# Performance work log

Measured on AMD Instinct MI355X. Metric: run time of the kernel, lower is better.

The kernel has to match this reference:

```python
import jax
import jax.numpy as jnp
from jax import lax

D_MODEL = 1024
BATCH = 2
SEQ = 8192
DEPTH = 2

GRID_W = 64
CTX_LEN = 256
HEAD_DIM = 64
A_Q_HEADS = 12
A_KV_HEADS = 4
B_GROUPS = 4
B_GROUP_DIM = 64
C_CHANNELS = 512
C_KERNEL = 31
D_HEADS = 8
NA_WIN_ROWS = 8
NA_WIN_COLS = 16
D_FF = 2816
ROPE_THETA = 10000.0
Q_BLOCK = 128
NORM_EPS = 1e-6
N_MOD = 9
FFN_RES_WEIGHT = 0.5

A_Q_W = A_Q_HEADS * HEAD_DIM
A_KV_W = A_KV_HEADS * HEAD_DIM
B_W = B_GROUPS * B_GROUP_DIM
AB_IN = A_Q_W + 2 * A_KV_W + B_W
AB_OUT = A_Q_W + B_W
D_W = D_HEADS * HEAD_DIM
CD_IN = 2 * C_CHANNELS + 3 * D_W
CD_OUT = C_CHANNELS + D_W


def _rmsnorm(x):
    xf = x.astype(jnp.float32)
    return (xf * lax.rsqrt(jnp.mean(xf * xf, axis=-1, keepdims=True) + NORM_EPS)).astype(x.dtype)


def _layernorm(x, w, b):
    xf = x.astype(jnp.float32)
    mu = jnp.mean(xf, axis=-1, keepdims=True)
    var = jnp.mean(jnp.square(xf - mu), axis=-1, keepdims=True)
    return ((xf - mu) * lax.rsqrt(var + NORM_EPS)).astype(x.dtype) * w + b


def _modulate(x, shift, scale):
    return _rmsnorm(x) * (1 + scale) + shift


def _swiglu(h, w_gate, w_up, w_down):
    return (jax.nn.silu(h @ w_gate) * (h @ w_up)) @ w_down


def _macaron_half(x, shift, scale, gate, w_gate, w_up, w_down):
    return x + FFN_RES_WEIGHT * gate * _swiglu(_modulate(x, shift, scale), w_gate, w_up, w_down)


def _rope_2d(x, pos_row, pos_col):
    half = x.shape[-1] // 2
    n_ax = half // 2
    inv = ROPE_THETA ** (-jnp.arange(n_ax, dtype=jnp.float32) / n_ax)
    ang = jnp.concatenate([pos_row[:, None] * inv, pos_col[:, None] * inv], axis=-1)
    cos = jnp.cos(ang)[None, :, None, :].astype(x.dtype)
    sin = jnp.sin(ang)[None, :, None, :].astype(x.dtype)
    x1, x2 = x[..., :half], x[..., half:]
    return jnp.concatenate([x1 * cos - x2 * sin, x2 * cos + x1 * sin], axis=-1)


def _attend(q, k, v):
    bsz, lq, heads, hd = q.shape
    kvh = k.shape[2]
    qg = q.reshape(bsz, lq, kvh, heads // kvh, hd)
    s = jnp.einsum('bqkgd,blkd->bkgql', qg, k).astype(jnp.float32) * (hd ** -0.5)
    p = jax.nn.softmax(s, axis=-1).astype(v.dtype)
    o = jnp.einsum('bkgql,blkd->bqkgd', p, v)
    return o.reshape(bsz, lq, heads * hd)


def _gqa_blocks(q, k_all, v_all):
    bsz, seq, heads, hd = q.shape
    qb = jnp.moveaxis(q.reshape(bsz, seq // Q_BLOCK, Q_BLOCK, heads, hd), 1, 0)
    out = lax.map(lambda qblk: _attend(qblk, k_all, v_all), qb)
    return jnp.moveaxis(out, 0, 1).reshape(bsz, seq, heads * hd)


def _fourier(h):
    bsz, length, _ = h.shape
    hg = h.reshape(bsz, length, B_GROUPS, B_GROUP_DIM).astype(jnp.float32)
    f = jnp.fft.fft2(hg, axes=(1, 3), norm='ortho').real
    return f.reshape(bsz, length, B_W).astype(h.dtype)


def _conv_module(a, g, dw_w, dw_b, ln_w, ln_b):
    u = a * jax.nn.sigmoid(g)
    y = lax.conv_general_dilated(u, dw_w[:, None, :], window_strides=(1,),
                                 padding=[(C_KERNEL // 2, C_KERNEL // 2)],
                                 dimension_numbers=('NWC', 'WIO', 'NWC'),
                                 feature_group_count=u.shape[-1]) + dw_b
    return jax.nn.silu(_layernorm(y, ln_w, ln_b))


def _neighbourhood_attention(q, k, v, kc, vc, rpb):
    bsz, seq, heads, hd = q.shape
    rows = seq // GRID_W
    wr = min(NA_WIN_ROWS, rows)
    wc = NA_WIN_COLS
    qg = q.reshape(bsz, rows, GRID_W, heads, hd)
    kg = k.reshape(bsz, rows, GRID_W, heads, hd)
    vg = v.reshape(bsz, rows, GRID_W, heads, hd)
    col_q = jnp.arange(GRID_W)
    col_idx = jnp.clip(col_q - wc // 2, 0, GRID_W - wc)[:, None] + jnp.arange(wc)[None, :]
    col_off = col_idx - col_q[:, None] + (NA_WIN_COLS - 1)
    scale = hd ** -0.5

    def row_block(r):
        start = jnp.clip(r - wr // 2, 0, rows - wr)
        qr = lax.dynamic_index_in_dim(qg, r, axis=1, keepdims=False)
        kn = lax.dynamic_slice_in_dim(kg, start, wr, axis=1)[:, :, col_idx]
        vn = lax.dynamic_slice_in_dim(vg, start, wr, axis=1)[:, :, col_idx]
        row_off = start + jnp.arange(wr) - r + (NA_WIN_ROWS - 1)
        bias = rpb[:, row_off[None, :, None], col_off[:, None, :]]
        s_nb = (jnp.einsum('bqhd,brqjhd->bhqrj', qr, kn).astype(jnp.float32) * scale
                + bias[None].astype(jnp.float32)).reshape(bsz, heads, GRID_W, wr * wc)
        s_cx = jnp.einsum('bqhd,blhd->bhql', qr, kc).astype(jnp.float32) * scale
        p = jax.nn.softmax(jnp.concatenate([s_nb, s_cx], axis=-1), axis=-1).astype(v.dtype)
        p_nb = p[..., :wr * wc].reshape(bsz, heads, GRID_W, wr, wc)
        p_cx = p[..., wr * wc:]
        return (jnp.einsum('bhqrj,brqjhd->bqhd', p_nb, vn)
                + jnp.einsum('bhql,blhd->bqhd', p_cx, vc))

    out = lax.map(row_block, jnp.arange(rows))
    return jnp.moveaxis(out, 0, 1).reshape(bsz, seq, heads * hd)


def _mixer_ab(hl, hc, w_in, w_out, q_norm, k_norm, with_ctx):
    bsz, seq, _ = hl.shape
    lc = hc.shape[1]
    t = jnp.arange(seq)
    row = (t // GRID_W).astype(jnp.float32)
    col = (t % GRID_W).astype(jnp.float32)
    cuts = [A_Q_W, A_Q_W + A_KV_W, A_Q_W + 2 * A_KV_W]
    q, k, v, f = jnp.split(hl @ w_in, cuts, axis=-1)
    q = _rope_2d(_rmsnorm(q.reshape(bsz, seq, A_Q_HEADS, HEAD_DIM)) * q_norm, row, col)
    k = _rope_2d(_rmsnorm(k.reshape(bsz, seq, A_KV_HEADS, HEAD_DIM)) * k_norm, row, col)
    v = v.reshape(bsz, seq, A_KV_HEADS, HEAD_DIM)
    if with_ctx:
        qc, kc, vc, fc = jnp.split(hc @ w_in, cuts, axis=-1)
    else:
        kc, vc = jnp.split(hc @ w_in[:, A_Q_W:A_Q_W + 2 * A_KV_W], [A_KV_W], axis=-1)
    kc = _rmsnorm(kc.reshape(bsz, lc, A_KV_HEADS, HEAD_DIM)) * k_norm
    vc = vc.reshape(bsz, lc, A_KV_HEADS, HEAD_DIM)
    k_all = jnp.concatenate([kc, k], axis=1)
    v_all = jnp.concatenate([vc, v], axis=1)
    yl = jnp.concatenate([_gqa_blocks(q, k_all, v_all), _fourier(f)], axis=-1) @ w_out
    if not with_ctx:
        return yl, None
    qc = _rmsnorm(qc.reshape(bsz, lc, A_Q_HEADS, HEAD_DIM)) * q_norm
    yc = jnp.concatenate([_attend(qc, kc, vc), _fourier(fc)], axis=-1) @ w_out
    return yl, yc


def _mixer_cd(hl, hc, w_in, w_out, dw_w, dw_b, ln_w, ln_b, rpb, with_ctx):
    bsz, seq, _ = hl.shape
    lc = hc.shape[1]
    cuts = [C_CHANNELS, 2 * C_CHANNELS, 2 * C_CHANNELS + D_W, 2 * C_CHANNELS + 2 * D_W]
    ga, gb, q, k, v = jnp.split(hl @ w_in, cuts, axis=-1)
    if with_ctx:
        gac, gbc, qc, kc, vc = jnp.split(hc @ w_in, cuts, axis=-1)
    else:
        kc, vc = jnp.split(hc @ w_in[:, 2 * C_CHANNELS + D_W:], [D_W], axis=-1)
    kc = kc.reshape(bsz, lc, D_HEADS, HEAD_DIM)
    vc = vc.reshape(bsz, lc, D_HEADS, HEAD_DIM)
    y_conv = _conv_module(ga, gb, dw_w, dw_b, ln_w, ln_b)
    y_na = _neighbourhood_attention(q.reshape(bsz, seq, D_HEADS, HEAD_DIM),
                                    k.reshape(bsz, seq, D_HEADS, HEAD_DIM),
                                    v.reshape(bsz, seq, D_HEADS, HEAD_DIM), kc, vc, rpb)
    yl = jnp.concatenate([y_conv, y_na], axis=-1) @ w_out
    if not with_ctx:
        return yl, None
    yc_conv = _conv_module(gac, gbc, dw_w, dw_b, ln_w, ln_b)
    yc_att = _attend(qc.reshape(bsz, lc, D_HEADS, HEAD_DIM), kc, vc)
    yc = jnp.concatenate([yc_conv, yc_att], axis=-1) @ w_out
    return yl, yc


def setup_inputs(seed: int = 0) -> dict:
    key = jax.random.key(seed)
    ks = jax.random.split(key, 21)
    n_even = (DEPTH + 1) // 2
    n_odd = DEPTH // 2

    def nrm(k, shape, scale):
        return jax.random.normal(k, shape, jnp.float32) * scale

    return {
        'x': nrm(ks[0], (BATCH, SEQ, D_MODEL), 1.0),
        'c': nrm(ks[1], (BATCH, D_MODEL), 1.0),
        'ctx': nrm(ks[2], (BATCH, CTX_LEN, D_MODEL), 1.0),
        'c_ctx': nrm(ks[3], (D_MODEL,), 1.0),
        'w_mod': nrm(ks[4], (DEPTH, D_MODEL, N_MOD * D_MODEL), 0.5 * D_MODEL ** -0.5),
        'b_mod': nrm(ks[5], (DEPTH, N_MOD * D_MODEL), 0.02),
        'ffn_w_gate': nrm(ks[6], (DEPTH, 2, D_MODEL, D_FF), D_MODEL ** -0.5),
        'ffn_w_up': nrm(ks[7], (DEPTH, 2, D_MODEL, D_FF), D_MODEL ** -0.5),
        'ffn_w_down': nrm(ks[8], (DEPTH, 2, D_FF, D_MODEL), D_FF ** -0.5),
        'ab_w_in': nrm(ks[9], (n_even, D_MODEL, AB_IN), D_MODEL ** -0.5),
        'ab_w_out': nrm(ks[10], (n_even, AB_OUT, D_MODEL), AB_OUT ** -0.5),
        'ab_q_norm': 1.0 + nrm(ks[11], (n_even, HEAD_DIM), 0.05),
        'ab_k_norm': 1.0 + nrm(ks[12], (n_even, HEAD_DIM), 0.05),
        'cd_w_in': nrm(ks[13], (n_odd, D_MODEL, CD_IN), D_MODEL ** -0.5),
        'cd_w_out': nrm(ks[14], (n_odd, CD_OUT, D_MODEL), CD_OUT ** -0.5),
        'cd_dw_w': nrm(ks[15], (n_odd, C_KERNEL, C_CHANNELS), C_KERNEL ** -0.5),
        'cd_dw_b': nrm(ks[16], (n_odd, C_CHANNELS), 0.02),
        'cd_ln_w': 1.0 + nrm(ks[17], (n_odd, C_CHANNELS), 0.05),
        'cd_ln_b': nrm(ks[18], (n_odd, C_CHANNELS), 0.02),
        'cd_rpb': nrm(ks[19], (n_odd, D_HEADS, 2 * NA_WIN_ROWS - 1, 2 * NA_WIN_COLS - 1), 0.1),
        'final_norm': 1.0 + nrm(ks[20], (D_MODEL,), 0.05),
    }


def reference(x, c, ctx, c_ctx, w_mod, b_mod, ffn_w_gate, ffn_w_up, ffn_w_down,
              ab_w_in, ab_w_out, ab_q_norm, ab_k_norm,
              cd_w_in, cd_w_out, cd_dw_w, cd_dw_b, cd_ln_w, cd_ln_b, cd_rpb, final_norm):
    bsz = x.shape[0]
    xl, xc = x, ctx
    for layer in range(DEPTH):
        last = layer == DEPTH - 1
        ml = (jax.nn.silu(c) @ w_mod[layer] + b_mod[layer]).reshape(bsz, N_MOD, 1, D_MODEL)
        mc = (jax.nn.silu(c_ctx) @ w_mod[layer] + b_mod[layer]).reshape(N_MOD, D_MODEL)
        xl = _macaron_half(xl, ml[:, 0], ml[:, 1], ml[:, 2],
                           ffn_w_gate[layer, 0], ffn_w_up[layer, 0], ffn_w_down[layer, 0])
        xc = _macaron_half(xc, mc[0], mc[1], mc[2],
                           ffn_w_gate[layer, 0], ffn_w_up[layer, 0], ffn_w_down[layer, 0])
        hl = _modulate(xl, ml[:, 3], ml[:, 4])
        hc = _modulate(xc, mc[3], mc[4])
        i = layer // 2
        if layer % 2 == 0:
            yl, yc = _mixer_ab(hl, hc, ab_w_in[i], ab_w_out[i], ab_q_norm[i], ab_k_norm[i], not last)
        else:
            yl, yc = _mixer_cd(hl, hc, cd_w_in[i], cd_w_out[i], cd_dw_w[i], cd_dw_b[i],
                               cd_ln_w[i], cd_ln_b[i], cd_rpb[i], not last)
        xl = xl + ml[:, 5] * yl
        xl = _macaron_half(xl, ml[:, 6], ml[:, 7], ml[:, 8],
                           ffn_w_gate[layer, 1], ffn_w_up[layer, 1], ffn_w_down[layer, 1])
        if not last:
            xc = xc + mc[5] * yc
            xc = _macaron_half(xc, mc[6], mc[7], mc[8],
                               ffn_w_gate[layer, 1], ffn_w_up[layer, 1], ffn_w_down[layer, 1])
    return _rmsnorm(xl) * final_norm
```

## Files before the change

kernel.hip:

```cpp
#include <hip/hip_runtime.h>
#include <hip/hip_cooperative_groups.h>
#include <cstdio>
namespace cg = cooperative_groups;

#ifndef MK_MULTI
#define MK_MULTI 0
#endif

#define LAS __attribute__((address_space(3)))
typedef unsigned short bf16_t;
typedef short bf16x8 __attribute__((ext_vector_type(8)));
typedef float f32x4 __attribute__((ext_vector_type(4)));
typedef float f32x2 __attribute__((ext_vector_type(2)));
typedef float f32x16 __attribute__((ext_vector_type(16)));
typedef unsigned u32x4 __attribute__((ext_vector_type(4)));
typedef unsigned u32x2 __attribute__((ext_vector_type(2)));

constexpr int TL = 16384, TCX = 512, TT = 16896, DM = 1024, DFF = 2816;
constexpr int SEQ = 8192, CTXL = 256, NKEY = 8448;
constexpr float LOG2E = 1.4426950408889634f;
constexpr float QSCALE = 0.125f * LOG2E;
constexpr int LDS_BYTES = 131072 + 16;

constexpr size_t SZ_W1T = (size_t)5632 * 1024 * 2, SZ_W2T = (size_t)1024 * 2816 * 2;
// ... 441 lines not shown
#pragma unroll
                        for (int j = 0; j < 4; ++j) v[n * 4 + j] = acc[ai][0][m][n][j] * frcp(1.0f + fexp2(-acc[ai][1][m][n][j]));
                    u32x4 w; w.x = cvt_pk_bf16(v[0], v[1]); w.y = cvt_pk_bf16(v[2], v[3]); w.z = cvt_pk_bf16(v[4], v[5]); w.w = cvt_pk_bf16(v[6], v[7]);
                    *(u32x4*)rowp = w;
                }
        }
    }
};

__device__ __forceinline__ void conv_tile(float* tl, const float* src, int ld, int col0, int k0, bf16_t* dst, int K) {
    const int tid = otid();
    { const int r = tid >> 4, c4 = (tid & 15) * 4;
#pragma unroll
      for (int i = 0; i < 2; ++i) { const int kk = r + 32 * i; const f32x4 v = *(const f32x4*)(src + (size_t)(k0 + kk) * ld + col0 + c4);
          tl[kk * 65 + c4 + 0] = v[0]; tl[kk * 65 + c4 + 1] = v[1]; tl[kk * 65 + c4 + 2] = v[2]; tl[kk * 65 + c4 + 3] = v[3]; } }
    __syncthreads();
    { const int nn = tid >> 3, kc = (tid & 7) * 8; float v[8];
#pragma unroll
      for (int j = 0; j < 8; ++j) v[j] = tl[(kc + j) * 65 + nn];
      u32x4 w; w.x = cvt_pk_bf16(v[0], v[1]); w.y = cvt_pk_bf16(v[2], v[3]); w.z = cvt_pk_bf16(v[4], v[5]); w.w = cvt_pk_bf16(v[6], v[7]);
      *(u32x4*)(dst + (size_t)nn * K + kc) = w; }
    __syncthreads();
}

__device__ void transpose_tiles(PP pp, char* lds, int part, int first, int stride, int total) {
    const int tid = otid();
    float* fl = (float*)lds;
    const int wid = __builtin_amdgcn_readfirstlane(tid >> 6), lane = tid & 63;
    float* wl = fl + 3200 + wid * (64 * 33);
    for (int it4 = first; it4 * 4 < total; it4 += stride) {
        int u = it4 * 4 + (wid >> 1); const int nh = wid & 1;
        const bool valid = u < total;
        if (!valid) u = 0;
        int t = u;
        if (part == 11) t = u < 704 ? 5632 + u : (u < 1024 ? 8448 + (u - 704) : 1408 + (u - 1024));
        if (part == 12) t = u < 256 ? 8768 + u : 6336 + (u - 256);
        if (part == 13) t = u < 1408 ? 2816 + u : 7040 + (u - 1408);
        if (part == 14) t = u < 640 ? 9024 + u : 4224 + (u - 640);
        if (part == 15) t = u < 256 ? 9664 + u : 7744 + (u - 256);
        const float* src; int ld, col0, K, ntk; bf16_t* dst; int j; bool perm = false; float wsc = 1.0f;
        if (t < 5632) {
            const int w = t / 1408; t %= 1408; K = 1024; ntk = 16; j = t / ntk;
            const int pn = j >> 2, q = j & 3;
            src = (q < 2 ? pp->in[6] : pp->in[7]) + (size_t)w * 1024 * 2816; ld = 2816; col0 = pn * 128 + (q & 1) * 64;
            wsc = q < 2 ? LOG2E : 1.0f / LOG2E;
            dst = (bf16_t*)(pp->ws + OFF_W1T + w * SZ_W1T);
        } else if (t < 5632 + 2816) {
            t -= 5632; const int w = t / 704; t %= 704; K = 2816; ntk = 44; j = t / ntk;
            src = pp->in[8] + (size_t)w * 2816 * 1024; ld = 1024; col0 = j * 64;
            dst = (bf16_t*)(pp->ws + OFF_W2T + w * SZ_W2T);
        } else if (t < 8448 + 320) {
            t -= 8448; K = 1024; ntk = 16; j = t / ntk; src = pp->in[9]; ld = 1536; col0 = j * 64; dst = (bf16_t*)(pp->ws + OFF_ABIN); perm = true;
        } else if (t < 8768 + 256) {
            t -= 8768; K = 1024; ntk = 16; j = t / ntk; src = pp->in[10]; ld = 1024; col0 = j * 64; dst = (bf16_t*)(pp->ws + OFF_ABOUT);
        } else if (t < 9024 + 640) {
            t -= 9024; K = 1024; ntk = 16; j = t / ntk; src = pp->in[13]; ld = 2560;
            if (j < 16) { const int pn = j >> 2, q = j & 3; col0 = (q < 2 ? 0 : 512) + pn * 128 + (q & 1) * 64; if (q >= 2) wsc = LOG2E;   } else { col0 = j * 64; perm = true; }
            dst = (bf16_t*)(pp->ws + OFF_CDIN);
        } else {
            t -= 9664; K = 1024; ntk = 16; j = t / ntk; src = pp->in[14]; ld = 1024; col0 = j * 64; dst = (bf16_t*)(pp->ws + OFF_CDOUT);
        }
        const int k0 = (t % ntk) * 64;
        int scol = col0 + nh * 32;
        if (perm) { const int C = j * 2 + nh, c8 = C & 7; scol = ((C >> 3) * 8 + (c8 & 3) * 2 + (c8 >> 2)) * 32; }
        const float* sp = src + (size_t)(k0 + (lane >> 3)) * ld + scol + (lane & 7) * 4;
        f32x4 v[8];
#pragma unroll
        for (int i = 0; i < 8; ++i) v[i] = __builtin_nontemporal_load((const f32x4*)(sp + (size_t)(8 * i) * ld));
#pragma unroll
        for (int i = 0; i < 8; ++i) { float* q = wl + (8 * i + (lane >> 3)) * 33 + (lane & 7) * 4; q[0] = v[i][0] * wsc; q[1] = v[i][1] * wsc; q[2] = v[i][2] * wsc; q[3] = v[i][3] * wsc; }
        __syncthreads();
        { const int nn = lane >> 1, kh = (lane & 1) * 32;
          bf16_t* dp = dst + (size_t)(j * 64 + nh * 32 + nn) * K + k0 + kh;
#pragma unroll
          for (int c = 0; c < 4; ++c) { float f[8];
#pragma unroll
              for (int e = 0; e < 8; ++e) f[e] = wl[(kh + c * 8 + e) * 33 + nn];
              u32x4 w; w.x = cvt_pk_bf16(f[0], f[1]); w.y = cvt_pk_bf16(f[2], f[3]); w.z = cvt_pk_bf16(f[4], f[5]); w.w = cvt_pk_bf16(f[6], f[7]);
              if (valid) *(u32x4*)(dp + c * 8) = w; } }
        __syncthreads();
    }
}

__device__ void prep_items(PP pp, char* lds, int lo, int hi, int first, int stride, bool rope_table) {
    const int tid = otid();
    float* fl = (float*)lds;
    for (int i = tid; i < 3072; i += 512) { const float c = i < 2048 ? pp->in[1][i] : pp->in[3][i - 2048]; fl[i] = c / (1.0f + expf(-c)); }
    float* ct = fl + 3072;
    float* st = fl + 3136;
    if (tid < 64) { float s, c; sincospif((float)tid / 32.0f, &s, &c); ct[tid] = c; st[tid] = s; }
    if (rope_table && blockIdx.x == gridDim.x - 1) {
        f32x2* cst = (f32x2*)(pp->ws + OFF_CS);
        for (int i = tid; i < 2048; i += 512) { const int pos = i >> 4, jj = i & 15; const float inv = powf(10000.0f, -(float)jj / 16.0f); const float ang = (float)pos * inv;
            float sn, cn; sincosf(ang, &sn, &cn); cst[i] = (f32x2){cn, sn}; }
    }
    float* red = fl + 3200;
    float* tl = fl + 3200;
    __syncthreads();
    constexpr int N_GEMV = 288, N_Z = 64, N_TR = 9920;
    for (int item = lo + first; item < hi; item += stride) {
        if (item < N_GEMV) {
            const int layer = item / 144, n0 = (item % 144) * 64, cl = tid & 15, ks = tid >> 4;
            const float* W = pp->in[4] + ((size_t)layer * 1024 + ks * 32) * 9216 + n0 + cl * 4;
            float a[3][4];
#pragma unroll
            for (int v = 0; v < 3; ++v)
#pragma unroll
                for (int j = 0; j < 4; ++j) a[v][j] = 0.f;
#pragma unroll 8
            for (int kk = 0; kk < 32; ++kk) {
                const f32x4 w = __builtin_nontemporal_load((const f32x4*)(W + (size_t)kk * 9216));
#pragma unroll
                for (int v = 0; v < 3; ++v) { const float s = fl[v * 1024 + ks * 32 + kk];
#pragma unroll
                    for (int j = 0; j < 4; ++j) a[v][j] += s * w[j]; }
            }
#pragma unroll
            for (int v = 0; v < 3; ++v)
#pragma unroll
                for (int j = 0; j < 4; ++j) red[(ks * 16 + cl) * 12 + v * 4 + j] = a[v][j];
            __syncthreads();
            if (tid < 192) { const int c2 = tid / 12, vj = tid % 12, v = vj >> 2, j = vj & 3; float s = 0.f;
                for (int k2 = 0; k2 < 32; ++k2) s += red[(k2 * 16 + c2) * 12 + vj];
                const int n = n0 + c2 * 4 + j;
                ((float*)(pp->ws + OFF_MOD))[(layer * 3 + v) * 9216 + n] = s + pp->in[5][layer * 9216 + n]; }
            __syncthreads();
        } else if (item < N_GEMV + N_Z) {
            const int zi = item - N_GEMV, g = zi >> 4, k0 = (zi & 15) * 64;
            const float* src = pp->in[9];
            { const int r = tid >> 4, c4 = (tid & 15) * 4;
#pragma unroll
              for (int i = 0; i < 2; ++i) { const int kk = r + 32 * i; const f32x4 v = *(const f32x4*)(src + (size_t)(k0 + kk) * 1536 + 1280 + g * 64 + c4);
                  tl[kk * 65 + c4 + 0] = v[0]; tl[kk * 65 + c4 + 1] = v[1]; tl[kk * 65 + c4 + 2] = v[2]; tl[kk * 65 + c4 + 3] = v[3]; } }
            __syncthreads();
            const int kk = tid & 63, mp0 = tid >> 6;
            bf16_t* dst = (bf16_t*)(pp->ws + OFF_ABIN) + (size_t)(1280 + g * 128) * 1024 + k0 + kk;
            for (int e = 0; e < 16; ++e) {
                const int nl = mp0 * 16 + e, m = nl >> 1, part = nl & 1;
                float s = 0.f;
                for (int c = 0; c < 64; ++c) { const int idx = (m * c) & 63; const float t = part ? -st[idx] : ct[idx]; s += tl[kk * 65 + c] * t; }
                dst[(size_t)nl * 1024] = f2bf(s);
            }
            __syncthreads();
        }
    }
    __syncthreads();
}

__device__ void prep_phase(PP pp, char* lds) {
    constexpr int N_TR = 9920;
    if (gridDim.x == 256) prep_items(pp, lds, 0, 288, blockIdx.x, gridDim.x, true);
    else prep_items(pp, lds, 0, 352, blockIdx.x, gridDim.x, true);
    if (gridDim.x == 256) transpose_tiles(pp, lds, 10, blockIdx.x, gridDim.x, 1408);
    else transpose_tiles(pp, lds, 0, blockIdx.x, gridDim.x, N_TR);
}

__device__ void norm_phase(const float* xlat, const float* xctx, int nrows, const float* modl, int si, int ci, bf16_t* h, int cmode, int nch, float* xs, const float* P) {
    const int tid = otid(), wid = tid >> 6, lane = tid & 63;
    const int nw = gridDim.x * 8;
    const int w0 = blockIdx.x * 8 + wid;
    const int nlat = nrows < TL ? nrows : TL, nctx = nrows - nlat;
    const int npre = (nctx > 0 && (w0 & 3) == 3) ? (nctx - (w0 >> 2) + (nw >> 2) - 1) / (nw >> 2) : 0;
    const int npair = (nlat - w0 + 2 * nw - 1) / (2 * nw);
    for (int itn = 0; itn < npre + (npair > 0 ? npair : 0); ++itn) {
        const bool pre = itn < npre;
        const int r0 = pre ? TL + (w0 >> 2) + itn * (nw >> 2) : w0 + (itn - npre) * 2 * nw;
        const int r1 = r0 + nw; const bool has1 = !pre && r1 < nlat;
        const int rr[2] = {r0, has1 ? r1 : r0};
        f32x4 x[2][4]; float ss[2] = {0.f, 0.f};
#pragma unroll
        for (int q = 0; q < 2; ++q) {
            const int r = rr[q];
            const float* src = r < TL ? xlat + (size_t)r * DM : xctx + (size_t)(r - TL) * DM;
#pragma unroll
            for (int i = 0; i < 4; ++i) x[q][i] = *(const f32x4*)(src + i * 256 + lane * 4);
        }
#pragma unroll
        for (int q = 0; q < 2; ++q) {
            const int r = rr[q];
            if (r >= TL && cmode != 0 && (q == 0 || has1)) {
                if (cmode == 2) {
                    for (int c = 0; c < nch; ++c) {
                        const float* pp = P + ((size_t)c * 512 + (r - TL)) * DM;
#pragma unroll
                        for (int i = 0; i < 4; ++i) x[q][i] += *(const f32x4*)(pp + i * 256 + lane * 4);
                    }
                }
#pragma unroll
                for (int i = 0; i < 4; ++i) *(f32x4*)(xs + (size_t)r * DM + i * 256 + lane * 4) = x[q][i];
            }
#pragma unroll
            for (int i = 0; i < 4; ++i) ss[q] += x[q][i][0] * x[q][i][0] + x[q][i][1] * x[q][i][1] + x[q][i][2] * x[q][i][2] + x[q][i][3] * x[q][i][3];
            ss[q] = wave_sum(ss[q], lane);
        }
#pragma unroll
        for (int q = 0; q < 2; ++q) {
            if (q == 1 && !has1) break;
            const int r = rr[q];
            const int v = r < SEQ ? 0 : (r < TL ? 1 : 2);
            const float* sh = modl + v * 9216 + si * 1024; const float* sc = modl + v * 9216 + ci * 1024;
            const float rs = rsqrtf(ss[q] * (1.0f / 1024.0f) + 1e-6f);
#pragma unroll
            for (int i = 0; i < 4; ++i) {
                const f32x4 s4 = *(const f32x4*)(sc + i * 256 + lane * 4), h4 = *(const f32x4*)(sh + i * 256 + lane * 4);
                const f32x4 y = x[q][i] * rs * (s4 + 1.0f) + h4;
                u32x2 w; w.x = cvt_pk_bf16(y[0], y[1]); w.y = cvt_pk_bf16(y[2], y[3]);
                *(u32x2*)(h + (size_t)r * DM + i * 256 + lane * 4) = w;
            }
        }
    }
}
__device__ void final_phase(const float* xs, const float* fn, float* out) {
    const int tid = otid(), wid = tid >> 6, lane = tid & 63;
    for (int r = blockIdx.x * 8 + wid; r < TL; r += gridDim.x * 8) {
        const float* src = xs + (size_t)r * DM;
        f32x4 x[4]; float ss = 0.f;
#pragma unroll
        for (int i = 0; i < 4; ++i) { x[i] = *(const f32x4*)(src + i * 256 + lane * 4); ss += x[i][0] * x[i][0] + x[i][1] * x[i][1] + x[i][2] * x[i][2] + x[i][3] * x[i][3]; }
        ss = wave_sum(ss, lane);
        const float rs = rsqrtf(ss * (1.0f / 1024.0f) + 1e-6f);
#pragma unroll
        for (int i = 0; i < 4; ++i) { const f32x4 w4 = *(const f32x4*)(fn + i * 256 + lane * 4); *(f32x4*)(out + (size_t)r * DM + i * 256 + lane * 4) = x[i] * rs * w4; }
    }
}

constexpr int AT_STAGE = 9216 + 9216, AT_RPB = 3 * AT_STAGE;
template <bool NOMAX>
__device__ __forceinline__ void attn_item(char* lds, const bf16_t* Qp, const bf16_t* Kp, const bf16_t* VTp, int ldv, int ntiles, bf16_t* Op, int ldo) {
    const int tid = otid(), wid = __builtin_amdgcn_readfirstlane(tid >> 6), lane = tid & 63;
    const int lr = lane & 31, lh = lane >> 5;
    bf16x8 qf[4];
#pragma unroll
    for (int kk = 0; kk < 4; ++kk) qf[kk] = *(const bf16x8*)(Qp + (size_t)(32 * wid + lr) * 64 + 16 * kk + 8 * lh);
    f32x16 o[2];
#pragma unroll
    for (int b = 0; b < 2; ++b)
#pragma unroll
        for (int i = 0; i < 16; ++i) o[b][i] = 0.f;
    float mrun = -1e30f, lrun = 0.f;
    u32x4 kreg, vreg;
    const bf16_t* kgp = Kp + tid * 8; const bf16_t* vgp = VTp + (size_t)(tid >> 3) * ldv + (tid & 7) * 8;
    const int kls = (tid >> 3) * 144 + (tid & 7) * 16, vls = 9216 + (tid >> 3) * 144 + (tid & 7) * 16;
    const int kfo = lr * 144 + lh * 16, vfo = 9216 + lr * 144 + lh * 16;
#define AT_SCHED __builtin_amdgcn_sched_barrier(0)
#define AT_GLOAD(t_) do { kreg = *(const u32x4*)(kgp + (size_t)(t_) * 4096); vreg = *(const u32x4*)(vgp + (t_) * 64); } while (0)
#define AT_LSTORE(s_) do { *(u32x4*)(lds + (s_) * AT_STAGE + kls) = kreg; *(u32x4*)(lds + (s_) * AT_STAGE + vls) = vreg; } while (0)
#define AT_KLOAD(KF, st_, kb_) do { const char* Ks_ = lds + (st_) * AT_STAGE + kfo + (kb_) * 4608; \
        _Pragma("unroll") for (int kk = 0; kk < 4; ++kk) KF[kk] = *(const bf16x8*)(Ks_ + kk * 32); } while (0)
#define AT_QKMMA(S, KF) do { \
        _Pragma("unroll") for (int i = 0; i < 16; ++i) S[i] = 0.f; \
        _Pragma("unroll") for (int kk = 0; kk < 4; ++kk) S = __builtin_amdgcn_mfma_f32_32x32x16_bf16(KF[kk], qf[kk], S, 0, 0, 0); } while (0)
#define AT_VLOAD(VF, st_, kb_) do { const char* Vs_ = lds + (st_) * AT_STAGE + vfo + (kb_) * 64; \
        _Pragma("unroll") for (int sl = 0; sl < 2; ++sl) _Pragma("unroll") for (int db = 0; db < 2; ++db) VF[sl][db] = *(const bf16x8*)(Vs_ + db * 4608 + sl * 32); } while (0)
#define AT_PVMMA(VF, PF) do { \
        _Pragma("unroll") for (int sl = 0; sl < 2; ++sl) _Pragma("unroll") for (int db = 0; db < 2; ++db) \
            o[db] = __builtin_amdgcn_mfma_f32_32x32x16_bf16(VF[sl][db], PF[sl], o[db], 0, 0, 0); } while (0)
#define AT_PACK(PF, S) do { _Pragma("unroll") for (int sl = 0; sl < 2; ++sl) { \
            u32x4 w_; w_.x = cvt_pk_bf16(S[8 * sl + 0], S[8 * sl + 1]); w_.y = cvt_pk_bf16(S[8 * sl + 2], S[8 * sl + 3]); \
            w_.z = cvt_pk_bf16(S[8 * sl + 4], S[8 * sl + 5]); w_.w = cvt_pk_bf16(S[8 * sl + 6], S[8 * sl + 7]); PF[sl] = __builtin_bit_cast(bf16x8, w_); } } while (0)
#define AT_STEP(SC, SN, T, HASN) do { const int t_ = (T); \
        constexpr bool hasn_ = HASN; \
        if (t_ + 2 < ntiles) AT_GLOAD(t_ + 2); \
        bf16x8 kfa_[4], kfb_[4]; bf16x8 vf0_[2][2], vf1_[2][2]; bf16x8 pf0_[2], pf1_[2]; \
        if (hasn_) AT_KLOAD(kfa_, sn, 0); \
        AT_SCHED; \
        if (hasn_) { AT_KLOAD(kfb_, sn, 1); AT_SCHED; AT_QKMMA(SN[0], kfa_); } \
        AT_VLOAD(vf0_, sc, 0); \
        AT_SCHED; \
        if (hasn_) AT_QKMMA(SN[1], kfb_); \
        AT_SCHED; \
        { \
            if constexpr (!NOMAX) { \
            float mx_ = max3f(SC[0][0], SC[1][0], SC[0][1]), my_ = max3f(SC[1][1], SC[0][2], SC[1][2]); \
            _Pragma("unroll") for (int i = 3; i < 15; i += 2) { mx_ = max3f(mx_, SC[0][i], SC[1][i]); my_ = max3f(my_, SC[0][i + 1], SC[1][i + 1]); } \
            mx_ = max3f(mx_, SC[0][15], SC[1][15]); mx_ = fmaxf(mx_, my_); \
            mx_ = fmaxf(mx_, shx32(mx_, lane)); \
            if (__builtin_amdgcn_ballot_w64(mx_ > mrun) != 0ull) { \
                const float mn_ = fmaxf(mrun, mx_); \
                const float alpha_ = fexp2(mrun - mn_); \
                mrun = mn_; \
                lrun *= alpha_; \
                _Pragma("unroll") for (int db = 0; db < 2; ++db) \
                _Pragma("unroll") for (int i = 0; i < 16; ++i) o[db][i] *= alpha_; \
            } \
            _Pragma("unroll") for (int kb = 0; kb < 2; ++kb) \
            _Pragma("unroll") for (int i = 0; i < 16; ++i) SC[kb][i] -= mrun; \
            } \
            float sum0_ = 0.f, sum1_ = 0.f, sum2_ = 0.f, sum3_ = 0.f; \
            _Pragma("unroll") for (int i = 0; i < 16; i += 4) { SC[0][i] = fexp2(SC[0][i]); SC[0][i + 1] = fexp2(SC[0][i + 1]); SC[0][i + 2] = fexp2(SC[0][i + 2]); SC[0][i + 3] = fexp2(SC[0][i + 3]); \
                sum0_ += SC[0][i]; sum1_ += SC[0][i + 1]; sum2_ += SC[0][i + 2]; sum3_ += SC[0][i + 3]; } \
            AT_PACK(pf0_, SC[0]); \
            AT_SCHED; \
            AT_VLOAD(vf1_, sc, 1); \
            AT_PVMMA(vf0_, pf0_); \
            AT_SCHED; \
            _Pragma("unroll") for (int i = 0; i < 16; i += 4) { SC[1][i] = fexp2(SC[1][i]); SC[1][i + 1] = fexp2(SC[1][i + 1]); SC[1][i + 2] = fexp2(SC[1][i + 2]); SC[1][i + 3] = fexp2(SC[1][i + 3]); \
                sum0_ += SC[1][i]; sum1_ += SC[1][i + 1]; sum2_ += SC[1][i + 2]; sum3_ += SC[1][i + 3]; } \
            lrun += (sum0_ + sum1_) + (sum2_ + sum3_); \
            AT_PACK(pf1_, SC[1]); \
            AT_SCHED; \
            AT_PVMMA(vf1_, pf1_); \
        } \
        if (t_ + 2 < ntiles) AT_LSTORE(sp); \
        { const int tmp_ = sc; sc = sn; sn = sp; sp = tmp_; } \
        __syncthreads(); } while (0)
// ... 76 lines not shown
#pragma unroll
                for (int i = 0; i < 16; ++i) s[kb][i] = 0.f;
#pragma unroll
                for (int kk = 0; kk < 4; ++kk) {
                    const bf16x8 kf = *(const bf16x8*)(Ks + (32 * kb + lr) * 144 + (16 * kk + 8 * lh) * 2);
                    s[kb] = __builtin_amdgcn_mfma_f32_32x32x16_bf16(kf, qf[kk], s[kb], 0, 0, 0);
                }
            }
            if (NA && t >= 4) {
                const float* rb = rpbs + 64 + (kr - na_r + 7) * 31 + 15 - na_c + 4 * lh;
#pragma unroll
                for (int kb = 0; kb < 2; ++kb)
#pragma unroll
                    for (int i = 0; i < 16; ++i) s[kb][i] = (s[kb][i] + rb[32 * kb + (i & 3) + 8 * (i >> 2)]) + madd[kb][i];
            }
            if constexpr (NOMAX) {
                float sum = 0.f;
#pragma unroll
                for (int kb = 0; kb < 2; ++kb)
#pragma unroll
                    for (int i = 0; i < 16; ++i) { s[kb][i] = fexp2(s[kb][i]); sum += s[kb][i]; }
                lrun += sum;
            } else {
                float mx = s[0][0];
    #pragma unroll
                for (int i = 1; i < 16; ++i) mx = fmaxf(mx, s[0][i]);
    #pragma unroll
                for (int i = 0; i < 16; ++i) mx = fmaxf(mx, s[1][i]);
                mx = fmaxf(mx, shx32(mx, lane));
                const float mn = fmaxf(mrun, mx), alpha = fexp2(mrun - mn);
                mrun = mn;
                float sum = 0.f;
    #pragma unroll
                for (int kb = 0; kb < 2; ++kb)
    #pragma unroll
                    for (int i = 0; i < 16; ++i) { s[kb][i] = fexp2(s[kb][i] - mn); sum += s[kb][i]; }
                lrun = lrun * alpha + sum;
    #pragma unroll
                for (int db = 0; db < 2; ++db)
    #pragma unroll
                    for (int i = 0; i < 16; ++i) o[db][i] *= alpha;
            }
#pragma unroll
            for (int kb = 0; kb < 2; ++kb)
#pragma unroll
                for (int sl = 0; sl < 2; ++sl) {
                    u32x4 w; w.x = cvt_pk_bf16(s[kb][8 * sl + 0], s[kb][8 * sl + 1]); w.y = cvt_pk_bf16(s[kb][8 * sl + 2], s[kb][8 * sl + 3]);
                    w.z = cvt_pk_bf16(s[kb][8 * sl + 4], s[kb][8 * sl + 5]); w.w = cvt_pk_bf16(s[kb][8 * sl + 6], s[kb][8 * sl + 7]);
                    const bf16x8 pf = __builtin_bit_cast(bf16x8, w);
#pragma unroll
                    for (int db = 0; db < 2; ++db) {
                        const bf16x8 vf = *(const bf16x8*)(Vs + (32 * db + lr) * 144 + (32 * kb + 16 * sl + 8 * lh) * 2);
                        o[db] = __builtin_amdgcn_mfma_f32_32x32x16_bf16(vf, pf, o[db], 0, 0, 0);
                    }
                }
        }
        if (t + 1 < ntiles) AT_LSTORE((t + 1) & 1);
        __syncthreads();
    }
#undef AT_GLOAD
#undef AT_LSTORE
    {
        float l = lrun + shx32(lrun, lane);
        const float inv = 1.0f / l;
        bf16_t* orow = Op + (size_t)(32 * wid + lr) * ldo;
#pragma unroll
        for (int db = 0; db < 2; ++db)
#pragma unroll
            for (int i4 = 0; i4 < 4; ++i4) {
                u32x2 w; w.x = cvt_pk_bf16(o[db][i4 * 4 + 0] * inv, o[db][i4 * 4 + 1] * inv); w.y = cvt_pk_bf16(o[db][i4 * 4 + 2] * inv, o[db][i4 * 4 + 3] * inv);
                *(u32x2*)(orow + 32 * db + 8 * i4 + 4 * lh) = w;
            }
    }
}

__device__ void fft_item(char* lds, const float* Z, int row0, int N, int logN, int col, bf16_t* cat, float scale) {
    const int tid = otid();
    f32x2* x = (f32x2*)lds;
    const f32x2* tw = (const f32x2*)(lds + 65536);
    for (int i = tid; i < N; i += 512) x[i] = *(const f32x2*)(Z + (size_t)(row0 + i) * 512 + col * 2);
    __syncthreads();
    for (int lh = logN - 1; lh >= 0; --lh) {
        const int half = 1 << lh, twsh = 12 - lh;
        for (int j = tid; j < (N >> 1); j += 512) {
            const int pos = j & (half - 1), i0 = ((j >> lh) << (lh + 1)) + pos, i1 = i0 + half;
            const f32x2 a = x[i0], b = x[i1], w = tw[pos << twsh];
            const f32x2 d = a - b;
            x[i0] = a + b;
            x[i1] = (f32x2){d.x * w.x - d.y * w.y, d.x * w.y + d.y * w.x};
        }
        __syncthreads();
    }
    for (int i = tid; i < N; i += 512) { const int k = (int)(__brev((unsigned)i) >> (32 - logN)); cat[(size_t)(row0 + k) * DM + 768 + col] = f2bf(x[i].x * scale); }
    __syncthreads();
}

__device__ void mix_ab_phase(PP pp, char* lds) {
    const int tid = otid(), bid = blockIdx.x;
    char* ws = pp->ws;
    bf16_t* cat = (bf16_t*)(ws + OFF_H);
    const float* Z = (const float*)(ws + A_Z);
    { f32x2* tw = (f32x2*)(lds + 65536);
      for (int j = tid; j < 4096; j += 512) { float s, c; sincospif((float)j / 4096.0f, &s, &c); tw[j] = (f32x2){c, -s}; } }
    __syncthreads();
    for (int ci = bid; ci < 1024; ci += gridDim.x) {
        int idx = ci & 511; const bool isctx = ci >= 512;
        if (gridDim.x == 256) idx = (bid & 7) * 64 + (bid >> 3) * 2 + ((ci >> 8) & 1);
        const int b = idx >> 8, col = idx & 255;
        if (!isctx) fft_item(lds, Z, b * SEQ, SEQ, 13, col, cat, 0.001381067932f  );
        else fft_item(lds, Z, TL + b * CTXL, CTXL, 8, col, cat, 0.0078125f  );
    }
    bool nomax;
    { float mq = 0.f, mk = 0.f;
      for (int i = 0; i < 64; ++i) { mq = fmaxf(mq, fabsf(pp->in[11][i])); mk = fmaxf(mk, fabsf(pp->in[12][i])); }
      const float bound = 64.0f * mq * mk * QSCALE;
      nomax = bound < 64.0f; }
    const bf16_t* Q = (const bf16_t*)(ws + A_Q); const bf16_t* QC = (const bf16_t*)(ws + A_QC);
    const bf16_t* Kall = (const bf16_t*)(ws + A_KALL); const bf16_t* VT = (const bf16_t*)(ws + A_VTALL);
    for (int it = bid; it < 24; it += gridDim.x) {
        const int b = it / 12, h = it % 12, kvh = h / 3;
        if (nomax) attn_item<true>(lds, QC + (size_t)(b * 12 + h) * CTXL * 64, Kall + (size_t)(b * 4 + kvh) * NKEY * 64, VT + (size_t)(b * 4 + kvh) * 64 * NKEY, NKEY, 4,
                  cat + (size_t)(TL + b * CTXL) * DM + h * 64, DM);
        else attn_item<false>(lds, QC + (size_t)(b * 12 + h) * CTXL * 64, Kall + (size_t)(b * 4 + kvh) * NKEY * 64, VT + (size_t)(b * 4 + kvh) * 64 * NKEY, NKEY, 4,
                  cat + (size_t)(TL + b * CTXL) * DM + h * 64, DM);
    }
    for (int e = bid; e < 768; e += gridDim.x) {
        int g, qb, bk;
        if (gridDim.x == 256) {
            bk = bid & 7;
            const int idx = (bid >> 3) * 3 + (e >> 8); g = idx % 3; qb = idx / 3;
        } else { g = e % 3; const int r1 = e / 3; qb = r1 & 31; bk = r1 >> 5; }
        const int b = bk >> 2, kvh = bk & 3, h = kvh * 3 + g;
        if (nomax) attn_item<true>(lds, Q + ((size_t)(b * 12 + h) * SEQ + qb * 256) * 64, Kall + (size_t)bk * NKEY * 64, VT + (size_t)bk * 64 * NKEY, NKEY, 132,
                  cat + (size_t)(b * SEQ + qb * 256) * DM + h * 64, DM);
        else attn_item<false>(lds, Q + ((size_t)(b * 12 + h) * SEQ + qb * 256) * 64, Kall + (size_t)bk * NKEY * 64, VT + (size_t)bk * 64 * NKEY, NKEY, 132,
                  cat + (size_t)(b * SEQ + qb * 256) * DM + h * 64, DM);
    }
}

__device__ void conv_item(PP pp, char* lds, int item) {
    const int tid = otid(), wid = tid >> 6, lane = tid & 63;
    const bf16_t* U = (const bf16_t*)(pp->ws + A_U);
    bf16_t* cat2 = (bf16_t*)(pp->ws + OFF_H);
    bf16_t* ut = (bf16_t*)lds;
    float* yt = (float*)(lds + 63488);
    const int t0 = item * 32, b = t0 >> 13, n0 = t0 & 8191;
    for (int c = tid; c < 62 * 64; c += 512) {
        const int rr = c >> 6, part = c & 63, n = n0 - 15 + rr;
        u32x4 v = (u32x4){0u, 0u, 0u, 0u};
        if (n >= 0 && n < SEQ) v = *(const u32x4*)(U + ((size_t)(b * SEQ + n)) * 512 + part * 8);
        *(u32x4*)(ut + rr * 512 + part * 8) = v;
    }
    float w[31];
#pragma unroll
    for (int j = 0; j < 31; ++j) w[j] = pp->in[15][j * 512 + tid];
    const float bias = pp->in[16][tid];
    __syncthreads();
#pragma unroll 1
    for (int tg = 0; tg < 4; ++tg) {
        float y[8];
#pragma unroll
        for (int t = 0; t < 8; ++t) y[t] = bias;
#pragma unroll
        for (int i = 0; i < 38; ++i) {
            const float uv = bf2f(ut[(tg * 8 + i) * 512 + tid]);
#pragma unroll
            for (int t = 0; t < 8; ++t) { const int j = i - t; if (j >= 0 && j < 31) y[t] += uv * w[j]; }
        }
#pragma unroll
        for (int t = 0; t < 8; ++t) yt[(tg * 8 + t) * 516 + tid] = y[t];
    }
    __syncthreads();
// ... 21 lines not shown
__device__ void mix_cd_phase(PP pp, char* lds) {
    const int tid = otid(), bid = blockIdx.x;
    char* ws = pp->ws;
    for (int it = bid; it < 512; it += gridDim.x) conv_item(pp, lds, it);
    bool nomax;
    { float bm = 0.f;
      for (int i = tid; i < 8 * 527; i += 512) bm = fmaxf(bm, fabsf(pp->in[19][i]));
      bm = fmaxf(bm, shx32(bm, tid & 63)); bm = fmaxf(bm, shx<16>(bm)); bm = fmaxf(bm, shx<8>(bm)); bm = fmaxf(bm, shx<4>(bm)); bm = fmaxf(bm, shx<2>(bm)); bm = fmaxf(bm, shx<1>(bm));
      float* red = (float*)(lds + 130048);
      if ((tid & 63) == 0) red[tid >> 6] = bm;
      __syncthreads();
      float bb = red[0];
      for (int i = 1; i < 8; ++i) bb = fmaxf(bb, red[i]);
      const unsigned* bw = (const unsigned*)(ws + OFF_BAR);
      const float q2 = __uint_as_float(bw[3600]), k2 = __uint_as_float(bw[3664]);
      const float bound = sqrtf(q2) * sqrtf(k2) * QSCALE * 1.02f + bb * LOG2E;
      nomax = bound < 64.0f;
      __syncthreads(); }
    const bf16_t* QN = (const bf16_t*)(ws + A_QN); const bf16_t* Kna = (const bf16_t*)(ws + A_KNA); const bf16_t* VT = (const bf16_t*)(ws + A_VTNA);
    bf16_t* cat2 = (bf16_t*)(ws + OFF_H);
    for (int it = bid; it < 512; it += gridDim.x) {
        int h, rb, b;
        if (gridDim.x == 256) { const int bh = (bid & 7) + 8 * (it >> 8); b = bh >> 3; h = bh & 7; rb = bid >> 3; }
        else { h = it & 7; rb = (it >> 3) & 31; b = it >> 8; }
        const int r0 = rb * 4;
        const int rs0 = min(max(r0 - 4, 0), 120), rs3 = min(max(r0 + 3 - 4, 0), 120);
        const int ntiles = 4 + (rs3 + 8 - rs0);
        float* rpbs = (float*)(lds + AT_RPB);
        for (int i = tid; i < 64 + 527 + 64; i += 512) rpbs[i] = (i >= 64 && i < 64 + 527) ? pp->in[19][h * 527 + i - 64] * LOG2E : 0.f;
        const bf16_t* qp = QN + ((size_t)(b * 8 + h) * SEQ + r0 * 64) * 64; const bf16_t* kp = Kna + (size_t)(b * 8 + h) * NKEY * 64; const bf16_t* vp = VT + (size_t)(b * 8 + h) * 64 * NKEY;
        bf16_t* op = cat2 + (size_t)(b * SEQ + r0 * 64) * DM + 512 + h * 64;
        if (nomax) attn_item_na<true, true>(lds, qp, kp, vp, NKEY, ntiles, rs0, op, DM, r0, rs0);
        else attn_item_na<true, false>(lds, qp, kp, vp, NKEY, ntiles, rs0, op, DM, r0, rs0);
    }
}

constexpr int NSTEPS = 22;
#define ST(op, a0, a1) ((op) | ((a0) << 4) | ((a1) << 8))
#define STN(a0, a1, nch) (1 | ((a0) << 4) | ((a1) << 8) | ((nch) << 12))
__constant__ int STEP_TAB[NSTEPS] = {
    ST(0, 0, 0),
    STN(0, 1, 0), ST(2, 0, 0), ST(3, 0, 2), STN(3, 4, 11), ST(4, 0, 0), ST(6, 0, 0), ST(3, 2, 5), STN(6, 7, 4), ST(2, 1, 0), ST(3, 1, 8),
    STN(0, 1, 11), ST(2, 0, 0), ST(3, 0, 2), STN(3, 4, 11), ST(4, 0, 0), ST(6, 0, 0), ST(3, 2, 5), STN(6, 7, 0), ST(2, 1, 0), ST(3, 1, 8),
    ST(7, 0, 0)};
__global__ void __launch_bounds__(512, 2) fwd_megakernel(Params p, int s0, int s1) {
    extern __shared__ __attribute__((aligned(16))) unsigned char shm[];
    char* lds = (char*)shm;
    volatile LAS unsigned* bst = (volatile LAS unsigned*)((LAS unsigned char*)shm + 131072);
    if (threadIdx.x == 0) { bst[0] = 0u; bst[1] = 0u; bst[2] = 0u; bst[3] = 0u; }
    __syncthreads();
    XcdBarrier gbar;
    { PP pp0 = (PP)__builtin_amdgcn_kernarg_segment_ptr(); gbar = xcd_barrier_post((unsigned*)(pp0->ws + OFF_BAR), bst); }
    if (s1 > 1000) cg::this_grid().sync();
#ifndef DUP_MASK
#define DUP_MASK 0u
#endif
    for (int sidx = s0; sidx < s1 + (int)__builtin_popcount(DUP_MASK); ++sidx) {
        if (sidx > s0) xcd_barrier(gbar);
        int step = sidx;
        if (DUP_MASK != 0u) { int acc = 0; step = 0; for (int q = 0; q < NSTEPS; ++q) { const int reps = 1 + (int)((DUP_MASK >> q) & 1u); if (sidx >= acc && sidx < acc + reps) step = q; acc += reps; } }
        PP pp = (PP)__builtin_amdgcn_kernarg_segment_ptr();
        asm volatile("" : "+s"(pp));
        char* ws = pp->ws;
        float* xs = (float*)(ws + OFF_XS);
        bf16_t* hbuf = (bf16_t*)(ws + OFF_H);
        bf16_t* act = (bf16_t*)(ws + OFF_A);
        const float* mod = (const float*)(ws + OFF_MOD);
        const int layer = step >= 11 ? 1 : 0;
        const float* modl = mod + layer * 3 * 9216;
        const int code = STEP_TAB[step];
        const int op = code & 15, a0 = (code >> 4) & 15, a1 = (code >> 8) & 15, nch = (code >> 12) & 15;
        const bool tail = step >= 17;
        const int Mrows = tail ? TL : TT;
        if (op == 0) prep_phase(pp, lds);
        else if (op == 1) {
            const bool first = step == 1;
            norm_phase(first ? pp->in[0] : xs, first ? pp->in[2] : xs + (size_t)TL * DM, Mrows, modl, a0, a1, hbuf, first ? 1 : (nch ? 2 : 0), nch, xs, (const float*)(ws + OFF_P));
        } else if (op == 2) {
            pg8::Gemm g{hbuf, (const bf16_t*)(ws + OFF_W1T + (size_t)(layer * 2 + a0) * SZ_W1T), Mrows, 5632, 1024};
            pg8::StaticOrder S; S.init(g.M, g.N, g.K, (int)gridDim.x, (int)blockIdx.x, false);
            EpiSwiglu E{act};
            pg8::gemm_phase(( LAS unsigned char*)shm, g, S, E);
            if (gridDim.x == 256 && blockIdx.x >= 172) {
                if (step == 2) { prep_items(pp, lds, 288, 352, (int)blockIdx.x - 172, 84, false); transpose_tiles(pp, lds, 11, (int)blockIdx.x - 172, 84, 2432); }
                if (step == 9) transpose_tiles(pp, lds, 13, (int)blockIdx.x - 172, 84, 2112);
                if (step == 12) transpose_tiles(pp, lds, 14, (int)blockIdx.x - 172, 84, 2048);
            }
        } else if (op == 3) {
            const bool mixout = a0 == 2, first = step == 3;
            const bf16_t* Bw = (const bf16_t*)(ws + (mixout ? (layer == 0 ? OFF_ABOUT : OFF_CDOUT) : OFF_W2T + (size_t)(layer * 2 + a0) * SZ_W2T));
            const pg8::Gemm g{mixout ? hbuf   : act, Bw, Mrows, 1024, mixout ? 1024 : 2816};
            const float* xl = first ? pp->in[0] : xs; const float* xc = first ? pp->in[2] - (size_t)TL * DM : xs;
            const EpiResid E{xl, xc, ws, layer * 3 * 9216 + a1 * 1024, mixout ? 1 : 0};
            pg8::StaticOrder S; S.init(g.M, g.N, g.K, (int)gridDim.x, (int)blockIdx.x, !tail);
            pg8::gemm_phase((LAS unsigned char*)shm, g, S, E);
        } else if (op == 4) {
            const bool l0 = layer == 0;
            pg8::Gemm g{hbuf, (const bf16_t*)(ws + (l0 ? OFF_ABIN : OFF_CDIN)), TT, l0 ? 1792 : 2560, 1024};
            pg8::StaticOrder S; S.init(g.M, g.N, g.K, (int)gridDim.x, (int)blockIdx.x, false);
            const EpiMixIn E{layer, ws, pp->in[11], pp->in[12]};
            pg8::gemm_phase((LAS unsigned char*)shm, g, S, E);
            if (gridDim.x == 256) {
                if (layer == 0 && blockIdx.x >= 206) transpose_tiles(pp, lds, 12, (int)blockIdx.x - 206, 50, 960);
                if (layer == 1 && blockIdx.x >= 148) transpose_tiles(pp, lds, 15, (int)blockIdx.x - 148, 108, 960);
            }
        } else if (op == 6) {
            if (layer == 0) mix_ab_phase(pp, lds); else mix_cd_phase(pp, lds);
        } else {
            final_phase(xs, pp->in[20], pp->out);
        }
    }
}

extern "C" void kernel_launch(void* const* d_in, const int* in_sizes, int n_in, void* d_out, int out_size, void* d_ws, size_t ws_size, hipStream_t stream) {
    static int grid_blocks = 0;
    if (!grid_blocks) {
        int dev = 0, cus = 0, per_cu = 0;
        hipGetDevice(&dev);
        hipDeviceGetAttribute(&cus, hipDeviceAttributeMultiprocessorCount, dev);
        hipFuncSetAttribute((const void*)fwd_megakernel, hipFuncAttributeMaxDynamicSharedMemorySize, LDS_BYTES);
        hipOccupancyMaxActiveBlocksPerMultiprocessor(&per_cu, fwd_megakernel, 512, LDS_BYTES);
        if (per_cu < 1) per_cu = 1;
        grid_blocks = cus * per_cu;
        if (grid_blocks > 256) grid_blocks = 256;
    }
    Params p{};
    for (int i = 0; i < 21; ++i) p.in[i] = (const float*)d_in[i];
    p.out = (float*)d_out; p.ws = (char*)d_ws;
    if (ws_size < WS_NEED) { fprintf(stderr, "workspace too small: %zu < %zu\n", ws_size, (size_t)WS_NEED); }
    hipMemsetAsync((char*)d_ws + OFF_BAR, 0, 16384, stream);
#if MK_MULTI
    for (int s = 0; s < NSTEPS; ++s) { int s0 = s, s1 = s + 1; hipLaunchKernelGGL(fwd_megakernel, dim3(grid_blocks), dim3(512), LDS_BYTES, stream, p, s0, s1); }
#else
    int s0 = 0, s1 = NSTEPS;
    void* args[] = {&p, &s0, &s1};
    hipError_t e = hipLaunchCooperativeKernel((const void*)fwd_megakernel, dim3(grid_blocks), dim3(512), args, LDS_BYTES, stream);
    if (e != hipSuccess) fprintf(stderr, "cooperative launch failed: %s (grid %d)\n", hipGetErrorString(e), grid_blocks);
#endif
}
```

Before: 2.348 ms.

## Move Z-item prep back into prep phase, pair rows in final norm, unroll FFT stages

Prep items for the Fourier-mixing matrix are computed again in the prep phase by all blocks, no longer deferred to idle blocks during the step-2 GEMM. The final RMSNorm now processes two rows per wave with loads issued up front and uses nontemporal stores. The 8192-point FFT butterfly loop is unrolled eight-fold so all LDS loads in a stage are issued before the stores. Together these trade overlap of the prep work against simpler scheduling and more memory-level parallelism in the small phases.

```diff
diff --git a/kernel.hip b/kernel.hip
--- a/kernel.hip
+++ b/kernel.hip
@@ -547,14 +547,14 @@
     }
 }
 
-__device__ void prep_items(PP pp, char* lds, int lo, int hi, int first, int stride, bool rope_table) {
+__device__ void prep_phase(PP pp, char* lds) {
     const int tid = otid();
     float* fl = (float*)lds;
     for (int i = tid; i < 3072; i += 512) { const float c = i < 2048 ? pp->in[1][i] : pp->in[3][i - 2048]; fl[i] = c / (1.0f + expf(-c)); }
     float* ct = fl + 3072;
     float* st = fl + 3136;
     if (tid < 64) { float s, c; sincospif((float)tid / 32.0f, &s, &c); ct[tid] = c; st[tid] = s; }
-    if (rope_table && blockIdx.x == gridDim.x - 1) {
+    if (blockIdx.x == gridDim.x - 1) {
         f32x2* cst = (f32x2*)(pp->ws + OFF_CS);
         for (int i = tid; i < 2048; i += 512) { const int pos = i >> 4, jj = i & 15; const float inv = powf(10000.0f, -(float)jj / 16.0f); const float ang = (float)pos * inv;
             float sn, cn; sincosf(ang, &sn, &cn); cst[i] = (f32x2){cn, sn}; }
@@ -563,7 +563,7 @@
     float* tl = fl + 3200;
     __syncthreads();
     constexpr int N_GEMV = 288, N_Z = 64, N_TR = 9920;
-    for (int item = lo + first; item < hi; item += stride) {
+    for (int item = blockIdx.x; item < N_GEMV + N_Z; item += gridDim.x) {
         if (item < N_GEMV) {
             const int layer = item / 144, n0 = (item % 144) * 64, cl = tid & 15, ks = tid >> 4;
             const float* W = pp->in[4] + ((size_t)layer * 1024 + ks * 32) * 9216 + n0 + cl * 4;
@@ -609,13 +609,6 @@
             __syncthreads();
         }
     }
-    __syncthreads();
-}
-
-__device__ void prep_phase(PP pp, char* lds) {
-    constexpr int N_TR = 9920;
-    if (gridDim.x == 256) prep_items(pp, lds, 0, 288, blockIdx.x, gridDim.x, true);
-    else prep_items(pp, lds, 0, 352, blockIdx.x, gridDim.x, true);
     if (gridDim.x == 256) transpose_tiles(pp, lds, 10, blockIdx.x, gridDim.x, 1408);
     else transpose_tiles(pp, lds, 0, blockIdx.x, gridDim.x, N_TR);
 }
@@ -677,15 +670,29 @@
 }
 __device__ void final_phase(const float* xs, const float* fn, float* out) {
     const int tid = otid(), wid = tid >> 6, lane = tid & 63;
-    for (int r = blockIdx.x * 8 + wid; r < TL; r += gridDim.x * 8) {
-        const float* src = xs + (size_t)r * DM;
-        f32x4 x[4]; float ss = 0.f;
-#pragma unroll
-        for (int i = 0; i < 4; ++i) { x[i] = *(const f32x4*)(src + i * 256 + lane * 4); ss += x[i][0] * x[i][0] + x[i][1] * x[i][1] + x[i][2] * x[i][2] + x[i][3] * x[i][3]; }
-        ss = wave_sum(ss, lane);
-        const float rs = rsqrtf(ss * (1.0f / 1024.0f) + 1e-6f);
-#pragma unroll
-        for (int i = 0; i < 4; ++i) { const f32x4 w4 = *(const f32x4*)(fn + i * 256 + lane * 4); *(f32x4*)(out + (size_t)r * DM + i * 256 + lane * 4) = x[i] * rs * w4; }
+    const int nw = gridDim.x * 8;
+    for (int r0 = blockIdx.x * 8 + wid; r0 < TL; r0 += 2 * nw) {
+        const int r1 = r0 + nw; const bool has1 = r1 < TL;
+        const int rr[2] = {r0, has1 ? r1 : r0};
+        f32x4 x[2][4]; float ss[2] = {0.f, 0.f};
+#pragma unroll
+        for (int q = 0; q < 2; ++q)
+#pragma unroll
+            for (int i = 0; i < 4; ++i) x[q][i] = *(const f32x4*)(xs + (size_t)rr[q] * DM + i * 256 + lane * 4);
+#pragma unroll
+        for (int q = 0; q < 2; ++q) {
+#pragma unroll
+            for (int i = 0; i < 4; ++i) ss[q] += x[q][i][0] * x[q][i][0] + x[q][i][1] * x[q][i][1] + x[q][i][2] * x[q][i][2] + x[q][i][3] * x[q][i][3];
+            ss[q] = wave_sum(ss[q], lane);
+        }
+#pragma unroll
+        for (int q = 0; q < 2; ++q) {
+            if (q == 1 && !has1) break;
+            const float rs = rsqrtf(ss[q] * (1.0f / 1024.0f) + 1e-6f);
+#pragma unroll
+            for (int i = 0; i < 4; ++i) { const f32x4 w4 = *(const f32x4*)(fn + i * 256 + lane * 4);
+                __builtin_nontemporal_store(x[q][i] * rs * w4, (f32x4*)(out + (size_t)rr[q] * DM + i * 256 + lane * 4)); }
+        }
     }
 }
 
@@ -928,12 +935,20 @@
     __syncthreads();
     for (int lh = logN - 1; lh >= 0; --lh) {
         const int half = 1 << lh, twsh = 12 - lh;
-        for (int j = tid; j < (N >> 1); j += 512) {
-            const int pos = j & (half - 1), i0 = ((j >> lh) << (lh + 1)) + pos, i1 = i0 + half;
-            const f32x2 a = x[i0], b = x[i1], w = tw[pos << twsh];
-            const f32x2 d = a - b;
-            x[i0] = a + b;
-            x[i1] = (f32x2){d.x * w.x - d.y * w.y, d.x * w.y + d.y * w.x};
+        if (N == 8192) {
+            f32x2 a[8], b[8], w[8]; int ia[8];
+#pragma unroll
+            for (int u = 0; u < 8; ++u) { const int j = tid + 512 * u, pos = j & (half - 1); ia[u] = ((j >> lh) << (lh + 1)) + pos; a[u] = x[ia[u]]; b[u] = x[ia[u] + half]; w[u] = tw[pos << twsh]; }
+#pragma unroll
+            for (int u = 0; u < 8; ++u) { const f32x2 d = a[u] - b[u]; x[ia[u]] = a[u] + b[u]; x[ia[u] + half] = (f32x2){d.x * w[u].x - d.y * w[u].y, d.x * w[u].y + d.y * w[u].x}; }
+        } else {
+            for (int j = tid; j < (N >> 1); j += 512) {
+                const int pos = j & (half - 1), i0 = ((j >> lh) << (lh + 1)) + pos, i1 = i0 + half;
+                const f32x2 a = x[i0], b = x[i1], w = tw[pos << twsh];
+                const f32x2 d = a - b;
+                x[i0] = a + b;
+                x[i1] = (f32x2){d.x * w.x - d.y * w.y, d.x * w.y + d.y * w.x};
+            }
         }
         __syncthreads();
     }
@@ -1121,7 +1136,7 @@
             EpiSwiglu E{act};
             pg8::gemm_phase(( LAS unsigned char*)shm, g, S, E);
             if (gridDim.x == 256 && blockIdx.x >= 172) {
-                if (step == 2) { prep_items(pp, lds, 288, 352, (int)blockIdx.x - 172, 84, false); transpose_tiles(pp, lds, 11, (int)blockIdx.x - 172, 84, 2432); }
+                if (step == 2) transpose_tiles(pp, lds, 11, (int)blockIdx.x - 172, 84, 2432);
                 if (step == 9) transpose_tiles(pp, lds, 13, (int)blockIdx.x - 172, 84, 2112);
                 if (step == 12) transpose_tiles(pp, lds, 14, (int)blockIdx.x - 172, 84, 2048);
             }
```

Measured after the change: 2.327 ms. Within noise of the previous version (-0.9%).
